# Kernel optimization log

Hardware: AMD Instinct MI355X
Metric: run time of the kernel (lower is better)

## Reference

```python
"""Hybrid autoregressive decoder trunk: 4 interleaved post-norm (DeepNorm) layers.

Layer i uses token mixer (i mod 3): 0 = multi-scale causal pooling mixer (PoolFormer style),
1 = forgetting attention (FoX), 2 = RG-LRU recurrent block (Hawk/Griffin). Every layer is
followed by a gated MLP with a causal depthwise width-3 convolution (ConvFFN).
Each sub-layer: x <- LayerNorm(alpha * x + sublayer(x)), alpha = (2*DEPTH)^(1/4).

Input  x: (BATCH, SEQ, D_MODEL) float32
Output  : (BATCH, SEQ, D_MODEL)
"""
import jax, jax.numpy as jnp
from jax import lax

D_MODEL = 2048
BATCH = 8
SEQ = 2048
DEPTH = 4

N_MIXERS = 3
POOL_WINDOWS = (2, 4, 8, 16)
POOL_GROUPS = len(POOL_WINDOWS)
POOL_GROUP = D_MODEL // POOL_GROUPS
N_HEADS = 16
HEAD_DIM = D_MODEL // N_HEADS
Q_BLOCK = 128
D_RNN = D_MODEL
RNN_HEADS = 16
RNN_BLOCK = D_RNN // RNN_HEADS
CONV_WIDTH = 4
LRU_C = 8.0
D_FF = 5632
FFN_CONV_WIDTH = 3
LN_EPS = 1e-5
ALPHA = (2.0 * DEPTH) ** 0.25
BETA = (8.0 * DEPTH) ** -0.25
N_POOL_LAYERS = (DEPTH + 2) // 3
N_ATTN_LAYERS = (DEPTH + 1) // 3
N_REC_LAYERS = DEPTH // 3


def layer_norm(x, g, b):
    xf = x.astype(jnp.float32)
    mu = jnp.mean(xf, axis=-1, keepdims=True)
    var = jnp.mean(jnp.square(xf - mu), axis=-1, keepdims=True)
    y = (xf - mu) * lax.rsqrt(var + LN_EPS)
    return (y * g.astype(jnp.float32) + b.astype(jnp.float32)).astype(x.dtype)


def causal_depthwise_conv(x, w, b):
    K = w.shape[0]
    S = x.shape[1]
    xp = jnp.pad(x, ((0, 0), (K - 1, 0), (0, 0)))
    out = b
    for k in range(K):
        out = out + xp[:, k:k + S] * w[k]
    return out


def pool_mixer(x, w, scale):
    B, S, _ = x.shape
    cs = jnp.cumsum(x.astype(jnp.float32), axis=1)
    pos = jnp.arange(1, S + 1, dtype=jnp.float32)[:, None]
    groups = []
    for g, win in enumerate(POOL_WINDOWS):
        sl = slice(g * POOL_GROUP, (g + 1) * POOL_GROUP)
        c = cs[..., sl]
        lag = jnp.pad(c, ((0, 0), (win, 0), (0, 0)))[:, :S]
        mean = (c - lag) / jnp.minimum(pos, float(win))
        groups.append(mean - x[..., sl].astype(jnp.float32))
    d = jnp.stack(groups, axis=2).astype(x.dtype)
    y = jnp.einsum('bsgc,gcd->bsgd', d, w).reshape(B, S, D_MODEL)
    return y * scale


def fox_attention(x, w_in, b_f, w_o):
    B, S, _ = x.shape
    proj = x @ w_in
    def heads(t):
        return t.reshape(B, S, N_HEADS, HEAD_DIM).transpose(0, 2, 1, 3)
    q = heads(proj[..., :D_MODEL])
    k = heads(proj[..., D_MODEL:2 * D_MODEL])
    v = heads(proj[..., 2 * D_MODEL:3 * D_MODEL])
    log_f = jax.nn.log_sigmoid((proj[..., 3 * D_MODEL:] + b_f).astype(jnp.float32))
    c = jnp.cumsum(log_f, axis=1).transpose(0, 2, 1)
    scale = HEAD_DIM ** -0.5
    outs = []
    for blk in range(S // Q_BLOCK):
        q0 = blk * Q_BLOCK
        q1 = q0 + Q_BLOCK
        qb = q[:, :, q0:q1]
        kb = k[:, :, :q1]
        vb = v[:, :, :q1]
        s = jnp.einsum('bhqd,bhkd->bhqk', qb, kb).astype(jnp.float32) * scale
        s = s + c[:, :, q0:q1, None] - c[:, :, None, :q1]
        mask = jnp.arange(q0, q1)[:, None] >= jnp.arange(q1)[None, :]
        s = jnp.where(mask, s, -jnp.inf)
        p = jax.nn.softmax(s, axis=-1).astype(v.dtype)
        outs.append(jnp.einsum('bhqk,bhkd->bhqd', p, vb))
    o = jnp.concatenate(outs, axis=2).transpose(0, 2, 1, 3).reshape(B, S, D_MODEL)
    return o @ w_o


def rglru_block(x, w_in, conv_w, conv_b, w_a, b_a, w_i, b_i, lam, w_o):
    B, S, _ = x.shape
    u = x @ w_in
    xb = u[..., :D_RNN]
    gate = jax.nn.gelu(u[..., D_RNN:], approximate=True)
    xb = causal_depthwise_conv(xb, conv_w, conv_b)
    xh = xb.reshape(B, S, RNN_HEADS, RNN_BLOCK)
    r_gate = jax.nn.sigmoid(jnp.einsum('bshc,hcd->bshd', xh, w_a).reshape(B, S, D_RNN) + b_a)
    i_gate = jax.nn.sigmoid(jnp.einsum('bshc,hcd->bshd', xh, w_i).reshape(B, S, D_RNN) + b_i)
    log_a = -LRU_C * r_gate.astype(jnp.float32) * jax.nn.softplus(-lam.astype(jnp.float32))
    a = jnp.exp(log_a)
    mult = jnp.sqrt(-jnp.expm1(2.0 * log_a))
    mult = mult.at[:, 0].set(1.0)
    bterm = mult * (i_gate * xb).astype(jnp.float32)

    def combine(left, right):
        a1, b1 = left
        a2, b2 = right
        return a1 * a2, a2 * b1 + b2

    _, h = lax.associative_scan(combine, (a, bterm), axis=1)
    y = h.astype(x.dtype) * gate
    return y @ w_o


def conv_ffn(x, w_up, conv_w, conv_b, w_down):
    h = causal_depthwise_conv(x @ w_up, conv_w, conv_b)
    g = h[..., :D_FF]
    v = h[..., D_FF:]
    return (jax.nn.silu(g) * v) @ w_down


def setup_inputs(seed: int = 0) -> dict:
    key = jax.random.key(seed)
    ks = jax.random.split(key, 24)

    def nrm(k, shape, s):
        return jax.random.normal(k, shape, jnp.float32) * s

    D = D_MODEL
    x = nrm(ks[0], (BATCH, SEQ, D), 1.0)
    pool_w = nrm(ks[1], (N_POOL_LAYERS, POOL_GROUPS, POOL_GROUP, POOL_GROUP), BETA * POOL_GROUP ** -0.5)
    pool_scale = 1.0 + nrm(ks[2], (N_POOL_LAYERS, D), 0.1)
    w_qk = nrm(ks[3], (N_ATTN_LAYERS, D, 2 * D), D ** -0.5)
    w_v = nrm(ks[4], (N_ATTN_LAYERS, D, D), BETA * D ** -0.5)
    w_f = nrm(ks[5], (N_ATTN_LAYERS, D, N_HEADS), D ** -0.5)
    attn_w_in = jnp.concatenate([w_qk, w_v, w_f], axis=-1)
    attn_b_f = 2.0 + nrm(ks[6], (N_ATTN_LAYERS, N_HEADS), 0.5)
    attn_w_o = nrm(ks[7], (N_ATTN_LAYERS, D, D), BETA * D ** -0.5)
    rec_w_in = nrm(ks[8], (N_REC_LAYERS, D, 2 * D_RNN), D ** -0.5)
    rec_conv_w = nrm(ks[9], (N_REC_LAYERS, CONV_WIDTH, D_RNN), CONV_WIDTH ** -0.5)
    rec_conv_b = nrm(ks[10], (N_REC_LAYERS, D_RNN), 0.01)
    rec_w_a = nrm(ks[11], (N_REC_LAYERS, RNN_HEADS, RNN_BLOCK, RNN_BLOCK), RNN_BLOCK ** -0.5)
    rec_b_a = nrm(ks[12], (N_REC_LAYERS, D_RNN), 0.01)
    rec_w_i = nrm(ks[13], (N_REC_LAYERS, RNN_HEADS, RNN_BLOCK, RNN_BLOCK), RNN_BLOCK ** -0.5)
    rec_b_i = nrm(ks[14], (N_REC_LAYERS, D_RNN), 0.01)
    a_c = jax.random.uniform(ks[15], (N_REC_LAYERS, D_RNN), jnp.float32, 0.9, 0.999)
    sig = a_c ** (1.0 / LRU_C)
    rec_lam = jnp.log(sig) - jnp.log1p(-sig)
    rec_w_o = nrm(ks[16], (N_REC_LAYERS, D_RNN, D), BETA * D_RNN ** -0.5)
    ln_g = 1.0 + nrm(ks[17], (DEPTH, 2, D), 0.05)
    ln_b = nrm(ks[18], (DEPTH, 2, D), 0.02)
    ffn_w_up = nrm(ks[19], (DEPTH, D, 2 * D_FF), D ** -0.5)
    ffn_conv_w = nrm(ks[20], (DEPTH, FFN_CONV_WIDTH, 2 * D_FF), FFN_CONV_WIDTH ** -0.5)
    ffn_conv_b = nrm(ks[21], (DEPTH, 2 * D_FF), 0.01)
    ffn_w_down = nrm(ks[22], (DEPTH, D_FF, D), BETA * D_FF ** -0.5)
    return {"x": x, "pool_w": pool_w, "pool_scale": pool_scale,
            "attn_w_in": attn_w_in, "attn_b_f": attn_b_f, "attn_w_o": attn_w_o,
            "rec_w_in": rec_w_in, "rec_conv_w": rec_conv_w, "rec_conv_b": rec_conv_b,
            "rec_w_a": rec_w_a, "rec_b_a": rec_b_a, "rec_w_i": rec_w_i, "rec_b_i": rec_b_i,
            "rec_lam": rec_lam, "rec_w_o": rec_w_o, "ln_g": ln_g, "ln_b": ln_b,
            "ffn_w_up": ffn_w_up, "ffn_conv_w": ffn_conv_w, "ffn_conv_b": ffn_conv_b,
            "ffn_w_down": ffn_w_down}


def reference(x, pool_w, pool_scale, attn_w_in, attn_b_f, attn_w_o, rec_w_in, rec_conv_w, rec_conv_b,
              rec_w_a, rec_b_a, rec_w_i, rec_b_i, rec_lam, rec_w_o, ln_g, ln_b,
              ffn_w_up, ffn_conv_w, ffn_conv_b, ffn_w_down):
    for layer in range(DEPTH):
        kind = layer % N_MIXERS
        j = layer // N_MIXERS
        if kind == 0:
            m = pool_mixer(x, pool_w[j], pool_scale[j])
        elif kind == 1:
            m = fox_attention(x, attn_w_in[j], attn_b_f[j], attn_w_o[j])
        else:
            m = rglru_block(x, rec_w_in[j], rec_conv_w[j], rec_conv_b[j], rec_w_a[j], rec_b_a[j],
                            rec_w_i[j], rec_b_i[j], rec_lam[j], rec_w_o[j])
        x = layer_norm(ALPHA * x + m, ln_g[layer, 0], ln_b[layer, 0])
        f = conv_ffn(x, ffn_w_up[layer], ffn_conv_w[layer], ffn_conv_b[layer], ffn_w_down[layer])
        x = layer_norm(ALPHA * x + f, ln_g[layer, 1], ln_b[layer, 1])
    return x
```

## Files before the change

### kernel.hip

```cpp
#include <hip/hip_runtime.h>
#include <hip/hip_bf16.h>
#include <hip/hip_cooperative_groups.h>
#include <cstdio>
#include <cstdint>
namespace cg = cooperative_groups;

#ifndef MK_MULTI
#define MK_MULTI 0
#endif

#define LAS __attribute__((address_space(3)))
typedef unsigned short bf16_t;
typedef short bf16x8 __attribute__((ext_vector_type(8)));
typedef short s16x4 __attribute__((ext_vector_type(4)));
typedef float f32x2 __attribute__((ext_vector_type(2)));
typedef float f32x4 __attribute__((ext_vector_type(4)));
typedef float f32x16 __attribute__((ext_vector_type(16)));
typedef unsigned u32x2 __attribute__((ext_vector_type(2)));
typedef unsigned u32x4 __attribute__((ext_vector_type(4)));

constexpr int NB = 8, SEQ = 2048, DM = 2048, T = NB * SEQ, FF = 5632, FF2 = 2 * FF, NH = 16;
constexpr float LN_EPS = 1e-5f;
constexpr float ALPHA = 1.681792830507429f;
constexpr int NQKV = 6400;
// ... 76 lines not shown
#define PG8_SCHED __builtin_amdgcn_sched_barrier(0)
#define PG8_ABASE(u) ((const char*)g.A + ((size_t)((u).pn / g.tpg) * g.a_gs) * 2 + (size_t)(u).pm * 2 * hstepA)
#define PG8_BBASE(u) ((const char*)g.Bt + (size_t)(u).pn * 2 * hstepB)
    Unit cur, nxt; int ui = 0;
    if (!S.next(0, cur)) return;
    f32x4 acc[2][2][4][2];
#pragma unroll
    for (int a = 0; a < 2; ++a)
#pragma unroll
        for (int b = 0; b < 2; ++b)
#pragma unroll
            for (int m = 0; m < 4; ++m)
#pragma unroll
                for (int n = 0; n < 2; ++n) acc[a][b][m][n] = (f32x4){0.f, 0.f, 0.f, 0.f};
    bf16x8 At[4][2], B0[2][2], B1[2][2];
    const char* cA = PG8_ABASE(cur); const char* cB = PG8_BBASE(cur);
    PG8_STAGE(PG8_SB(0, 0), cB, voffB); PG8_STAGE(PG8_SA(0, 0), cA, voffA); PG8_STAGE(PG8_SB(0, 1), cB + hstepB, voffB); PG8_STAGE(PG8_SA(0, 1), cA + hstepA, voffA);
    if (wr == 1) PG8_BAR;
    PG8_WAIT_V(4); PG8_BAR;
    PG8_STAGE(PG8_SB(1, 0), cB + kstep, voffB); PG8_STAGE(PG8_SA(1, 0), cA + kstep, voffA); PG8_STAGE(PG8_SB(1, 1), cB + hstepB + kstep, voffB);
    PG8_WAIT_V(6); PG8_BAR;
    for (;;) {
        const bool has_next = S.next(ui + 1, nxt);
        const char* nA = has_next ? PG8_ABASE(nxt) : cA; const char* nB = has_next ? PG8_BBASE(nxt) : cB;
        for (int t = 0; t < nt; t += 2) {
            const bool last = (t == nt - 2);
            const char* a1 = cA + (size_t)(t + 1) * kstep;
            const char* a2 = last ? nA : cA + (size_t)(t + 2) * kstep; const char* b2 = last ? nB : cB + (size_t)(t + 2) * kstep;
            const char* a3 = a2 + kstep; const char* b3 = b2 + kstep;
            PG8_LDB(B0, 0, 0); PG8_SCHED; PG8_LDA(At, 0, 0); PG8_STAGE(PG8_SA(1, 1), a1 + hstepA, voffA);
            PG8_WAIT_L(8); PG8_BAR; PG8_WAIT_L(0); PG8_MMA(0, 0, At, B0); PG8_BAR; PG8_SCHED;
            PG8_LDB(B1, 0, 1); PG8_STAGE(PG8_SB(0, 0), b2, voffB);
            PG8_BAR; PG8_WAIT_L(0); PG8_MMA(0, 1, At, B1); PG8_BAR;
            PG8_LDA(At, 0, 1); PG8_STAGE(PG8_SA(0, 0), a2, voffA);
            PG8_BAR; PG8_WAIT_L(0); PG8_MMA(1, 0, At, B0); PG8_BAR; PG8_SCHED;
            PG8_STAGE(PG8_SB(0, 1), b2 + hstepB, voffB);
            PG8_WAIT_V(6); PG8_BAR; PG8_MMA(1, 1, At, B1); PG8_BAR;
            PG8_LDB(B0, 1, 0); PG8_SCHED; PG8_LDA(At, 1, 0); PG8_STAGE(PG8_SA(0, 1), a2 + hstepA, voffA);
            PG8_WAIT_L(8); PG8_BAR; PG8_WAIT_L(0); PG8_MMA(0, 0, At, B0); PG8_BAR; PG8_SCHED;
            PG8_LDB(B1, 1, 1); PG8_STAGE(PG8_SB(1, 0), b3, voffB);
            PG8_BAR; PG8_WAIT_L(0); PG8_MMA(0, 1, At, B1); PG8_BAR;
            PG8_LDA(At, 1, 1); PG8_STAGE(PG8_SA(1, 0), a3, voffA);
            PG8_BAR; PG8_WAIT_L(0); PG8_MMA(1, 0, At, B0); PG8_BAR; PG8_SCHED;
            PG8_STAGE(PG8_SB(1, 1), b3 + hstepB, voffB);
            PG8_WAIT_V(6); PG8_BAR; PG8_MMA(1, 1, At, B1); PG8_BAR;
        }
        E(acc, cur, wr, wc, fr, fq);
        if (!has_next) break;
#pragma unroll
        for (int a = 0; a < 2; ++a)
#pragma unroll
            for (int b = 0; b < 2; ++b)
#pragma unroll
                for (int m = 0; m < 4; ++m)
#pragma unroll
                    for (int n = 0; n < 2; ++n) acc[a][b][m][n] = (f32x4){0.f, 0.f, 0.f, 0.f};
        cur = nxt; cA = nA; cB = nB; ++ui;
    }
    PG8_WAIT_V(0);
    if (wr == 0) PG8_BAR;
    PG8_BAR;
#undef PG8_SA
#undef PG8_SB
#undef PG8_STAGE
#undef PG8_LDA
#undef PG8_LDB
#undef PG8_MMA
#undef PG8_WAIT_V
#undef PG8_WAIT_L
#undef PG8_BAR
#undef PG8_SCHED
#undef PG8_ABASE
#undef PG8_BBASE
}


struct EpiRes {
    static constexpr bool PERM = true;
    const float* R; float* Y; const float* cs; const float* pst; const float* pg; const float* pb;
    __device__ __forceinline__ void operator()(const f32x4 (&acc)[2][2][4][2], const Unit& u, int wr, int wc, int fr, int fq) const {
        asm volatile("" : "+v"(fr), "+v"(fq));
        const int urow = u.pm * BM + wr * 64, ucol = u.pn * BM + wc * 32;
        const unsigned l4 = (unsigned)(fr * DM + 8 * fq) * 4u, ls = (unsigned)fr * 8u, lc = (unsigned)fq * 32u;
        f32x4 ra0[2], ra1[2], rb0[2], rb1[2]; f32x2 sa[2], sb[2];
        f32x4 g0 = {1.f, 1.f, 1.f, 1.f}, g1 = g0, b0 = {0.f, 0.f, 0.f, 0.f}, b1 = b0, c0 = g0, c1v = g0;
#define ER_LOAD(r0, r1, sv, ai, bj, mh) do { _Pragma("unroll") for (int mm = 0; mm < 2; ++mm) { const int m = 2 * (mh) + mm; const size_t uo = (size_t)(urow + (ai) * HALF + m * 16) * DM + ucol + (bj) * HALF; \
            const char* rp = (const char*)(R + uo) + l4; r0[mm] = *(const f32x4*)rp; r1[mm] = *(const f32x4*)(rp + 16); \
            sv[mm] = pst ? *(const f32x2*)((const char*)(pst + (size_t)(urow + (ai) * HALF + m * 16) * 2) + ls) : (f32x2){0.f, 1.f}; } } while (0)
#define ER_COLS(bj) do { const int cu = ucol + (bj) * HALF; \
            if (pst) { const char* gp = (const char*)(pg + cu) + lc; const char* bp = (const char*)(pb + cu) + lc; \
                g0 = *(const f32x4*)gp; g1 = *(const f32x4*)(gp + 16); b0 = *(const f32x4*)bp; b1 = *(const f32x4*)(bp + 16); } \
            if (cs) { const char* cp = (const char*)(cs + cu) + lc; c0 = *(const f32x4*)cp; c1v = *(const f32x4*)(cp + 16); } } while (0)
#define ER_PROC(r0, r1, sv, ai, bj, mh) do { const int cu = ucol + (bj) * HALF; \
            _Pragma("unroll") for (int mm = 0; mm < 2; ++mm) { const int m = 2 * (mh) + mm; const size_t uo = (size_t)(urow + (ai) * HALF + m * 16) * DM + cu; \
                f32x4 q0 = r0[mm], q1 = r1[mm]; \
                if (pst) { q0 = (q0 - sv[mm].x) * sv[mm].y * g0 + b0; q1 = (q1 - sv[mm].x) * sv[mm].y * g1 + b1; } \
                char* yp = (char*)(Y + uo) + l4; \
                *(f32x4*)yp = q0 * ALPHA + acc[ai][bj][m][0] * c0; *(f32x4*)(yp + 16) = q1 * ALPHA + acc[ai][bj][m][1] * c1v; } } while (0)
        ER_COLS(0);
        ER_LOAD(ra0, ra1, sa, 0, 0, 0); asm volatile("" ::: "memory");
        ER_LOAD(rb0, rb1, sb, 0, 0, 1); asm volatile("" ::: "memory");
        ER_PROC(ra0, ra1, sa, 0, 0, 0); asm volatile("" ::: "memory");
        ER_LOAD(ra0, ra1, sa, 1, 0, 0); asm volatile("" ::: "memory");
        ER_PROC(rb0, rb1, sb, 0, 0, 1); asm volatile("" ::: "memory");
        ER_LOAD(rb0, rb1, sb, 1, 0, 1); asm volatile("" ::: "memory");
        ER_PROC(ra0, ra1, sa, 1, 0, 0); asm volatile("" ::: "memory");
        ER_LOAD(ra0, ra1, sa, 0, 1, 0); asm volatile("" ::: "memory");
        ER_PROC(rb0, rb1, sb, 1, 0, 1); asm volatile("" ::: "memory");
        ER_COLS(1); asm volatile("" ::: "memory");
        ER_LOAD(rb0, rb1, sb, 0, 1, 1); asm volatile("" ::: "memory");
        ER_PROC(ra0, ra1, sa, 0, 1, 0); asm volatile("" ::: "memory");
        ER_LOAD(ra0, ra1, sa, 1, 1, 0); asm volatile("" ::: "memory");
        ER_PROC(rb0, rb1, sb, 0, 1, 1); asm volatile("" ::: "memory");
        ER_LOAD(rb0, rb1, sb, 1, 1, 1); asm volatile("" ::: "memory");
        ER_PROC(ra0, ra1, sa, 1, 1, 0); asm volatile("" ::: "memory");
        ER_PROC(rb0, rb1, sb, 1, 1, 1); asm volatile("" ::: "memory");
#undef ER_LOAD
#undef ER_COLS
#undef ER_PROC
    }
};

__device__ __forceinline__ float gelu_tanh(float x) {
    const float u = 0.7978845608028654f * (x + 0.044715f * x * x * x);
    const float e = __expf(2.f * u);
    const float th = 1.f - 2.f * __builtin_amdgcn_rcpf(1.f + e);
    return 0.5f * x * (1.f + th);
}

struct EpiGen {
    static constexpr bool PERM = true;
    bf16_t* O; int ldc; int mode; float* FG;
    __device__ __forceinline__ void operator()(const f32x4 (&acc)[2][2][4][2], const Unit& u, int wr, int wc, int fr, int fq) const {
        asm volatile("" : "+v"(fr), "+v"(fq));
        const int row0 = u.pm * BM + wr * 64 + fr; const int pn = u.pn;
        bf16_t* base = O; int ld = ldc; int colt = pn * BM; bool act = false;
        if (mode == 1) {
            if (pn == 24) {
                if (wc == 0 && fq < 2) {
#pragma unroll
                    for (int ai = 0; ai < 2; ++ai)
#pragma unroll
                        for (int m = 0; m < 4; ++m) { float* p = FG + (size_t)(row0 + ai * HALF + m * 16) * 16 + 8 * fq;
                            *(f32x4*)p = acc[ai][0][m][0]; *(f32x4*)(p + 4) = acc[ai][0][m][1]; }
                }
                return;
            }
            base = O + (size_t)(pn >> 3) * ((size_t)T * DM); colt = (pn & 7) * BM;
        } else if (mode == 2) {
            base = O + (size_t)(pn >> 3) * ((size_t)T * DM); colt = (pn & 7) * BM; act = (pn >= 8);
        }
        const int col0 = colt + wc * 32 + 8 * fq;
#pragma unroll
        for (int ai = 0; ai < 2; ++ai)
#pragma unroll
            for (int m = 0; m < 4; ++m) { bf16_t* rowp = base + (size_t)(row0 + ai * HALF + m * 16) * ld + col0;
#pragma unroll
                for (int bj = 0; bj < 2; ++bj) { f32x4 v0 = acc[ai][bj][m][0], v1 = acc[ai][bj][m][1];
                    if (act) {
#pragma unroll
                        for (int j = 0; j < 4; ++j) { v0[j] = gelu_tanh(v0[j]); v1[j] = gelu_tanh(v1[j]); } }
                    u32x4 w; w.x = cvt_pk_bf16(v0[0], v0[1]); w.y = cvt_pk_bf16(v0[2], v0[3]); w.z = cvt_pk_bf16(v1[0], v1[1]); w.w = cvt_pk_bf16(v1[2], v1[3]);
                    *(u32x4*)(rowp + bj * HALF) = w; } }
    }
};

struct EpiGates {
    static constexpr bool PERM = false;
    const float* b_a; const float* b_i; const float* SP; const bf16_t* XBC; bf16_t* LA; bf16_t* BTb;
    __device__ __forceinline__ void operator()(const f32x4 (&acc)[2][2][4][2], const Unit& u, int wr, int wc, int fr, int fq) const {
        asm volatile("" : "+v"(fr), "+v"(fq));
        const int row0 = u.pm * BM + wr * 64 + fr, ch0 = u.pn * 128 + wc * 32 + 4 * fq;
#pragma unroll
        for (int n = 0; n < 2; ++n) {
            const f32x4 ba = *(const f32x4*)(b_a + ch0 + 16 * n), bi = *(const f32x4*)(b_i + ch0 + 16 * n), sp = *(const f32x4*)(SP + ch0 + 16 * n);
#pragma unroll
            for (int ai = 0; ai < 2; ++ai)
#pragma unroll
                for (int m = 0; m < 4; ++m) { const int t = row0 + ai * HALF + m * 16; const bool first = (t & (SEQ - 1)) == 0;
                    const size_t off = (size_t)t * DM + ch0 + 16 * n;
                    const u32x2 xw = *(const u32x2*)(XBC + off); const float xb[4] = {bf_lo(xw.x), bf_hi(xw.x), bf_lo(xw.y), bf_hi(xw.y)};
                    f32x4 av, bv;
#pragma unroll
                    for (int j = 0; j < 4; ++j) {
                        const float r = __builtin_amdgcn_rcpf(1.f + __expf(-(acc[ai][0][m][n][j] + ba[j])));
                        const float ig = __builtin_amdgcn_rcpf(1.f + __expf(-(acc[ai][1][m][n][j] + bi[j])));
                        const float la = -8.f * r * sp[j];
                        const float a = __expf(la);
                        const float z = 2.f * la;
                        const float ser = -z * (1.f + 0.5f * z * (1.f + (1.f / 3.f) * z * (1.f + 0.25f * z)));
                        const float em = (z > -0.1f) ? ser : (1.f - a * a);
                        const float mult = first ? 1.f : sqrtf(em);
                        av[j] = la; bv[j] = mult * ig * xb[j]; }
                    u32x2 wa, wb; wa.x = cvt_pk_bf16(av[0], av[1]); wa.y = cvt_pk_bf16(av[2], av[3]); wb.x = cvt_pk_bf16(bv[0], bv[1]); wb.y = cvt_pk_bf16(bv[2], bv[3]);
                    *(u32x2*)(LA + off) = wa; *(u32x2*)(BTb + off) = wb;
                    asm volatile("" ::: "memory"); }
        }
    }
};
}

namespace att {
// ... 208 lines not shown
}
__device__ __forceinline__ void attn_phase(char* lds, const bf16* Q, const bf16* K, const bf16* V, bf16* O, const float* FG, const float* b_f) {
    float* bias_l = (float*)(lds + 131072);
    const int G = my_grid(), total = 512;
    const int bx = my_bid(); const int vid = (G % 8 == 0) ? (bx % 8) * (G / 8) + bx / 8 : bx;
    int L = vid; if (L >= total) return;
    int bh = L >> 2, x = L & 3, pass = 0, slot = 0;
    BlockRef cur = mkref(bh, x, Q, K, V, O);
    fox_bias(bias_l, bias_l + 2 * SEQ, FG, b_f, bh >> 4, bh & 15);
    if (L + G < total) { const int b2 = (L + G) >> 2; fox_bias(bias_l + SEQ, bias_l + 2 * SEQ, FG, b_f, b2 >> 4, b2 & 15); }
    Seam S;
    prime(cur, lds, S);
    for (;;) {
        const bool more_pass = pass == 0, more_item = (L + G < total) && slot == 0, last = !more_pass && !more_item;
        int bhn = bh, xn = x, passn = 1, Ln = L;
        if (!more_pass) { passn = 0; Ln = more_item ? L + G : L; bhn = Ln >> 2; xn = Ln & 3; }
        const BlockRef nxt = last ? cur : mkref(bhn, passn ? 7 - xn : xn, Q, K, V, O);
        block(cur, nxt, lds, S, bias_l + slot * SEQ);
        if (last) break;
        if (!more_pass) slot = 1;
        cur = nxt; bh = bhn; x = xn; pass = passn; L = Ln;
    }
}
}

__device__ __forceinline__ void convT(float* tile, const float* src, int K, int Nsrc, int Ndst, bf16_t* dst, int rot) {
    const int tid = my_tid(), G = my_grid();
    const int ntn = Ndst / 128, ntk = K / 128, ntiles = ntn * ntk;
    for (int ti = (my_bid() + rot) % G; ti < ntiles; ti += G) {
        const int tk = ti / ntn, tn = ti % ntn;
        const int c4 = (tid & 31) * 4, n = tn * 128 + c4;
        f32x4 v[8];
#pragma unroll
        for (int i = 0; i < 8; ++i) { const int k = (tid >> 5) + 16 * i;
            v[i] = (n < Nsrc) ? *(const f32x4*)(src + (size_t)(tk * 128 + k) * Nsrc + n) : (f32x4){0.f, 0.f, 0.f, 0.f}; }
#pragma unroll
        for (int i = 0; i < 8; ++i) { const int k = (tid >> 5) + 16 * i; *(f32x4*)(tile + k * 132 + c4) = v[i]; }
        __syncthreads();
        const int nn = tid & 127, kg0 = tid >> 7;
#pragma unroll
        for (int j = 0; j < 4; ++j) { const int kg = kg0 + 4 * j; const float* tp = tile + (kg * 8) * 132 + nn;
            u32x4 w; w.x = cvt_pk_bf16(tp[0], tp[132]); w.y = cvt_pk_bf16(tp[2 * 132], tp[3 * 132]); w.z = cvt_pk_bf16(tp[4 * 132], tp[5 * 132]); w.w = cvt_pk_bf16(tp[6 * 132], tp[7 * 132]);
            *(u32x4*)(dst + (size_t)(tn * 128 + nn) * K + tk * 128 + kg * 8) = w; }
        __syncthreads();
    }
}
__device__ __forceinline__ void conv_gates(const float* w_a, const float* w_i, bf16_t* dst) {
    const int n = 4096 * 256;
    for (int i = my_bid() * 512 + my_tid(); i < n; i += my_grid() * 512) {
        const int k = i & 255, row = i >> 8, h = row >> 8, gate = (row >> 7) & 1, d = row & 127;
        float v = 0.f;
        if ((k >> 7) == (h & 1)) v = (gate ? w_i : w_a)[((size_t)h * 128 + (k & 127)) * 128 + d];
        dst[i] = (bf16_t)(cvt_pk_bf16(v, 0.f) & 0xffffu);
    }
}

__device__ __forceinline__ void pool_diff(const float* X, bf16_t* DB) {
    const int nitems = NB * 64 * 512;
    for (int item = my_bid() * 512 + my_tid(); item < nitems; item += my_grid() * 512) {
        const int c4 = item & 511, tc = (item >> 9) & 63, b = item >> 15;
        const int win = 2 << (c4 >> 7), t0 = tc * 32;
        const float* xp = X + (size_t)b * SEQ * DM + c4 * 4;
        bf16_t* dp = DB + (size_t)b * SEQ * DM + c4 * 4;
        f32x4 s = {0.f, 0.f, 0.f, 0.f};
        int ts = t0 - win; if (ts < 0) ts = 0;
        for (int t = ts; t < t0; ++t) s += *(const f32x4*)(xp + (size_t)t * DM);
#pragma unroll 8
        for (int t = t0; t < t0 + 32; ++t) {
            const f32x4 v = *(const f32x4*)(xp + (size_t)t * DM);
            f32x4 old = {0.f, 0.f, 0.f, 0.f};
            if (t - win >= 0) old = *(const f32x4*)(xp + (size_t)(t - win) * DM);
            s += v - old;
            const int cnt = (t + 1 < win) ? t + 1 : win;
            const float inv = 1.0f / (float)cnt;
            const f32x4 d = s * inv - v;
            u32x2 w; w.x = cvt_pk_bf16(d[0], d[1]); w.y = cvt_pk_bf16(d[2], d[3]);
            *(u32x2*)(dp + (size_t)t * DM) = w;
        }
    }
}

__device__ __forceinline__ void ln_phase(float* Y, const float* g, const float* bta, bf16_t* XBFp, float* st, bool inplace) {
    const int wid = my_tid() >> 6, lane = my_tid() & 63;
    for (int row = my_bid() * 8 + wid; row < T; row += my_grid() * 8) {
        float* yp = Y + (size_t)row * DM;
        f32x4 v[8];
#pragma unroll
        for (int i = 0; i < 8; ++i) v[i] = *(const f32x4*)(yp + (i * 64 + lane) * 4);
        float s = 0.f;
#pragma unroll
        for (int i = 0; i < 8; ++i) s += (v[i][0] + v[i][1]) + (v[i][2] + v[i][3]);
#pragma unroll
        for (int o = 32; o >= 1; o >>= 1) s += __shfl_xor(s, o);
        const float mean = s * (1.0f / DM);
        float q = 0.f;
#pragma unroll
        for (int i = 0; i < 8; ++i) { const f32x4 d = v[i] - mean; q += (d[0] * d[0] + d[1] * d[1]) + (d[2] * d[2] + d[3] * d[3]); }
#pragma unroll
        for (int o = 32; o >= 1; o >>= 1) q += __shfl_xor(q, o);
        const float rstd = 1.0f / sqrtf(q * (1.0f / DM) + LN_EPS);
        if (lane == 0) *(f32x2*)(st + (size_t)row * 2) = (f32x2){mean, rstd};
#pragma unroll
        for (int i = 0; i < 8; ++i) { const int c = (i * 64 + lane) * 4;
            const f32x4 gg = *(const f32x4*)(g + c), bb = *(const f32x4*)(bta + c);
            const f32x4 y = (v[i] - mean) * rstd * gg + bb;
            if (inplace) *(f32x4*)(yp + c) = y;
            u32x2 w; w.x = cvt_pk_bf16(y[0], y[1]); w.y = cvt_pk_bf16(y[2], y[3]);
            *(u32x2*)(XBFp + (size_t)row * DM + c) = w; }
    }
}

__device__ __forceinline__ void unpack8(const u32x4 w, float* f) {
    f[0] = bf_lo(w.x); f[1] = bf_hi(w.x); f[2] = bf_lo(w.y); f[3] = bf_hi(w.y); f[4] = bf_lo(w.z); f[5] = bf_hi(w.z); f[6] = bf_lo(w.w); f[7] = bf_hi(w.w);
}
__device__ __forceinline__ void convgate_phase(const bf16_t* H, const float* cw, const float* cb, bf16_t* ACT) {
    constexpr int CL = 92, NCH = (SEQ + CL - 1) / CL;
    const int nf8 = FF / 8, nitems = NB * NCH * nf8;
    for (int item = my_bid() * 512 + my_tid(); item < nitems; item += my_grid() * 512) {
        const int f8 = item % nf8, rest = item / nf8, tc = rest % NCH, b = rest / NCH;
        const int f = f8 * 8, t0 = tc * CL, t1 = (t0 + CL < SEQ) ? t0 + CL : SEQ;
        float wg[3][8], wv[3][8], bg[8], bv[8];
#pragma unroll
        for (int k = 0; k < 3; ++k)
#pragma unroll
            for (int h = 0; h < 2; ++h) { const f32x4 a = *(const f32x4*)(cw + (size_t)k * FF2 + f + 4 * h), c = *(const f32x4*)(cw + (size_t)k * FF2 + FF + f + 4 * h);
#pragma unroll
                for (int j = 0; j < 4; ++j) { wg[k][4 * h + j] = a[j]; wv[k][4 * h + j] = c[j]; } }
#pragma unroll
        for (int h = 0; h < 2; ++h) { const f32x4 a = *(const f32x4*)(cb + f + 4 * h), c = *(const f32x4*)(cb + FF + f + 4 * h);
#pragma unroll
            for (int j = 0; j < 4; ++j) { bg[4 * h + j] = a[j]; bv[4 * h + j] = c[j]; } }
        const bf16_t* hp = H + (size_t)b * SEQ * FF2 + f;
        bf16_t* ap = ACT + (size_t)b * SEQ * FF + f;
        float g1[8], g2[8], v1[8], v2[8];
        if (t0 == 0) {
#pragma unroll
            for (int j = 0; j < 8; ++j) { g1[j] = 0.f; g2[j] = 0.f; v1[j] = 0.f; v2[j] = 0.f; }
        } else {
            unpack8(*(const u32x4*)(hp + (size_t)(t0 - 1) * FF2), g1); unpack8(*(const u32x4*)(hp + (size_t)(t0 - 2) * FF2), g2);
            unpack8(*(const u32x4*)(hp + (size_t)(t0 - 1) * FF2 + FF), v1); unpack8(*(const u32x4*)(hp + (size_t)(t0 - 2) * FF2 + FF), v2);
        }
#pragma unroll 4
        for (int t = t0; t < t1; ++t) {
            float g0[8], v0[8];
            unpack8(*(const u32x4*)(hp + (size_t)t * FF2), g0); unpack8(*(const u32x4*)(hp + (size_t)t * FF2 + FF), v0);
            float o[8];
#pragma unroll
            for (int j = 0; j < 8; ++j) {
                const float gg = bg[j] + wg[0][j] * g2[j] + wg[1][j] * g1[j] + wg[2][j] * g0[j];
                const float vv = bv[j] + wv[0][j] * v2[j] + wv[1][j] * v1[j] + wv[2][j] * v0[j];
                o[j] = gg * __builtin_amdgcn_rcpf(1.f + __expf(-gg)) * vv;
                g2[j] = g1[j]; g1[j] = g0[j]; v2[j] = v1[j]; v1[j] = v0[j];
            }
            u32x4 w; w.x = cvt_pk_bf16(o[0], o[1]); w.y = cvt_pk_bf16(o[2], o[3]); w.z = cvt_pk_bf16(o[4], o[5]); w.w = cvt_pk_bf16(o[6], o[7]);
            *(u32x4*)(ap + (size_t)t * FF) = w;
        }
    }
}
__device__ __forceinline__ void conv4_phase(const bf16_t* XBR, const float* cw, const float* cb, bf16_t* XBC) {
    const int nitems = NB * 64 * 256;
    for (int item = my_bid() * 512 + my_tid(); item < nitems; item += my_grid() * 512) {
        const int c8 = item & 255, tc = (item >> 8) & 63, b = item >> 14;
        const int c = c8 * 8, t0 = tc * 32;
        float w[4][8], bb[8];
#pragma unroll
        for (int k = 0; k < 4; ++k)
#pragma unroll
            for (int h = 0; h < 2; ++h) { const f32x4 a = *(const f32x4*)(cw + (size_t)k * DM + c + 4 * h);
#pragma unroll
                for (int j = 0; j < 4; ++j) w[k][4 * h + j] = a[j]; }
#pragma unroll
        for (int h = 0; h < 2; ++h) { const f32x4 a = *(const f32x4*)(cb + c + 4 * h);
#pragma unroll
            for (int j = 0; j < 4; ++j) bb[4 * h + j] = a[j]; }
        const bf16_t* xp = XBR + (size_t)b * SEQ * DM + c;
        bf16_t* op = XBC + (size_t)b * SEQ * DM + c;
        float x1[8], x2[8], x3[8];
        if (t0 == 0) {
#pragma unroll
            for (int j = 0; j < 8; ++j) { x1[j] = 0.f; x2[j] = 0.f; x3[j] = 0.f; }
        } else {
            unpack8(*(const u32x4*)(xp + (size_t)(t0 - 1) * DM), x1); unpack8(*(const u32x4*)(xp + (size_t)(t0 - 2) * DM), x2); unpack8(*(const u32x4*)(xp + (size_t)(t0 - 3) * DM), x3);
        }
#pragma unroll 4
        for (int t = t0; t < t0 + 32; ++t) {
            float x0[8]; unpack8(*(const u32x4*)(xp + (size_t)t * DM), x0);
            float o[8];
#pragma unroll
            for (int j = 0; j < 8; ++j) { o[j] = bb[j] + w[0][j] * x3[j] + w[1][j] * x2[j] + w[2][j] * x1[j] + w[3][j] * x0[j]; x3[j] = x2[j]; x2[j] = x1[j]; x1[j] = x0[j]; }
            u32x4 wv; wv.x = cvt_pk_bf16(o[0], o[1]); wv.y = cvt_pk_bf16(o[2], o[3]); wv.z = cvt_pk_bf16(o[4], o[5]); wv.w = cvt_pk_bf16(o[6], o[7]);
            *(u32x4*)(op + (size_t)t * DM) = wv;
// ... 41 lines not shown
#define XB_TOP      3328
#define XB_TOPGEN   3392
#define XCD_BAR_WORDS 3456
#define XB_SPIN_CAP (1u << 18)
__device__ __forceinline__ unsigned xb_ld(unsigned* p)              { return __hip_atomic_load(p, __ATOMIC_RELAXED, __HIP_MEMORY_SCOPE_AGENT); }
__device__ __forceinline__ unsigned xb_add(unsigned* p, unsigned v) { return __hip_atomic_fetch_add(p, v, __ATOMIC_RELAXED, __HIP_MEMORY_SCOPE_AGENT); }
__device__ __forceinline__ unsigned xb_xcc_id() { return (unsigned)__builtin_amdgcn_s_getreg((3 << 11) | 20) & 0xFu; }
#define XB_SPIN(cond, bar) do { unsigned _sp = 0; while (cond) { __builtin_amdgcn_s_sleep(1); \
    if ((++_sp & 255u) == 0u) { if (xb_ld(&(bar)[XB_TMO])) break; if (_sp > XB_SPIN_CAP) { atomicAdd(&(bar)[XB_TMO], 1u); break; } } } } while (0)
struct XcdBarrier { unsigned* bar; unsigned x; volatile LAS unsigned* st; };
__device__ __forceinline__ XcdBarrier xcd_barrier_post(unsigned* bar, volatile LAS unsigned* st) {
    XcdBarrier b; b.bar = bar; b.x = xb_xcc_id(); b.st = st;
    if (threadIdx.x == 0) (void)xb_add(&bar[XB_XCNT(b.x)], 1u);
    return b;
}
__device__ __forceinline__ void xcd_barrier_complete(unsigned* bar, unsigned x, unsigned& nloc, unsigned& nx) {
    const unsigned G = gridDim.x * gridDim.y * gridDim.z;
    unsigned sum, cnt, mine, sp = 0u;
    for (;;) {
        sum = 0u; cnt = 0u; mine = 0u;
#pragma unroll
        for (unsigned j = 0; j < 16; ++j) { const unsigned c = xb_ld(&bar[XB_XCNT(j)]); sum += c; cnt += (c > 0u) ? 1u : 0u; mine = (j == x) ? c : mine; }
        if (sum == G) break;
        __builtin_amdgcn_s_sleep(1);
        if ((++sp & 255u) == 0u) { if (xb_ld(&bar[XB_TMO])) break; if (sp > XB_SPIN_CAP) { atomicAdd(&bar[XB_TMO], 1u); break; } }
    }
    nloc = mine > 0u ? mine : 1u; nx = cnt > 0u ? cnt : 1u;
}
__device__ __forceinline__ void xcd_barrier(const XcdBarrier& b) {
    asm volatile("s_waitcnt vmcnt(0)" ::: "memory");
    __syncthreads();
    if (threadIdx.x == 0) {
        unsigned* bar = b.bar;
        __builtin_amdgcn_s_waitcnt(0);
        unsigned nloc = b.st[0], nx = b.st[1];
        if (nloc == 0u) { xcd_barrier_complete(bar, b.x, nloc, nx); b.st[0] = nloc; b.st[1] = nx; }
        const unsigned old = xb_add(&bar[XB_XSUB(b.x)], 1u);
        const unsigned gen = old / nloc;
        if (old + 1u == (gen + 1u) * nloc) {
            __builtin_amdgcn_fence(__ATOMIC_RELEASE, "agent");
            asm volatile("s_waitcnt vmcnt(0)" ::: "memory");
            const unsigned og = xb_add(&bar[XB_TOP], 1u);
            const unsigned tg = og / nx;
            if (og + 1u == (tg + 1u) * nx) xb_add(&bar[XB_TOPGEN], 1u);
            else XB_SPIN(xb_ld(&bar[XB_TOPGEN]) == tg, bar);
            __builtin_amdgcn_fence(__ATOMIC_ACQUIRE, "agent");
            xb_add(&bar[XB_XGEN(b.x)], 1u);
            asm volatile("s_waitcnt vmcnt(0)" ::: "memory");
        } else {
            XB_SPIN(xb_ld(&bar[XB_XGEN(b.x)]) == gen, bar);
            __builtin_amdgcn_fence(__ATOMIC_ACQUIRE, "agent");
            asm volatile("s_waitcnt vmcnt(0)" ::: "memory");
        }
    }
    __syncthreads();
}

struct Params { const float* in[21]; float* out; unsigned char* ws; int ph_lo, ph_hi; };

__global__ void __launch_bounds__(512) mega(Params p) {
    extern __shared__ __attribute__((aligned(16))) unsigned char smem[];
    cg::grid_group grid = cg::this_grid();
    LAS unsigned char* lds = (LAS unsigned char*)smem;
    unsigned char* ws = p.ws;
    const int G = gridDim.x;
    const float* x_in = p.in[0];
    bf16_t* W_UP = (bf16_t*)(ws + WS_WUP); bf16_t* W_DN = (bf16_t*)(ws + WS_WDN); bf16_t* W_POOL = (bf16_t*)(ws + WS_WPOOL);
    bf16_t* W_AIN = (bf16_t*)(ws + WS_WAIN); bf16_t* W_AO = (bf16_t*)(ws + WS_WAO); bf16_t* W_RIN = (bf16_t*)(ws + WS_WRIN);
    bf16_t* W_RG = (bf16_t*)(ws + WS_WRG); bf16_t* W_RO = (bf16_t*)(ws + WS_WRO);
    float* XB = (float*)(ws + WS_XB); bf16_t* XBF = (bf16_t*)(ws + WS_XBF);
    bf16_t* Hb = (bf16_t*)(ws + WS_H); bf16_t* ACTb = (bf16_t*)(ws + WS_ACT);
    float* SPb = (float*)(ws + WS_SP); float* STS = (float*)(ws + WS_ST); float* FG = (float*)(ws + WS_FG); float* CP = (float*)(ws + WS_CP); float* CH = (float*)(ws + WS_CH);
    bf16_t* DB = Hb;
    bf16_t* Qb = Hb; bf16_t* Kb = (bf16_t*)(ws + WS_H + TD2); bf16_t* Vb = (bf16_t*)(ws + WS_H + 2 * TD2); bf16_t* Ob = ACTb;
    bf16_t* XBR = Hb; bf16_t* GATE = (bf16_t*)(ws + WS_H + TD2); bf16_t* XBC = (bf16_t*)(ws + WS_H + 2 * TD2); bf16_t* BTb = (bf16_t*)(ws + WS_H + 3 * TD2);
    bf16_t* LA = (bf16_t*)(ws + WS_ACT); bf16_t* YG = Hb;

    volatile LAS unsigned* xst = (volatile LAS unsigned*)(lds + 131072 + 16384 + 32);
    if (threadIdx.x == 0) { xst[0] = 0u; xst[1] = 0u; }
    __syncthreads();
    XcdBarrier xbar; xbar.bar = (unsigned*)(ws + WS_BAR); xbar.x = 0; xbar.st = xst;
    if (!MK_MULTI) xbar = xcd_barrier_post((unsigned*)(ws + WS_BAR), xst);
    int ph = 0; const int lo = p.ph_lo, hi = p.ph_hi;
#define RUN(...) do { if (ph >= lo && ph < hi) { __VA_ARGS__; if (ph + 1 < hi) { if (ph == lo) grid.sync(); else xcd_barrier(xbar); } } ++ph; } while (0)

    RUN({
        float* tile = (float*)smem;
        for (int l = 0; l < 4; ++l) convT(tile, p.in[17] + (size_t)l * DM * FF2, DM, FF2, FF2, W_UP + (size_t)l * FF2 * DM, l * 64);
        for (int l = 0; l < 4; ++l) convT(tile, p.in[20] + (size_t)l * FF * DM, FF, DM, DM, W_DN + (size_t)l * DM * FF, l * 64 + 32);
        for (int lg = 0; lg < 8; ++lg) convT(tile, p.in[1] + (size_t)lg * 512 * 512, 512, 512, 512, W_POOL + (size_t)lg * 512 * 512, lg * 16);
        convT(tile, p.in[3], DM, 3 * DM + NH, NQKV, W_AIN, 128);
        convT(tile, p.in[5], DM, DM, DM, W_AO, 160);
        convT(tile, p.in[6], DM, 2 * DM, 2 * DM, W_RIN, 192);
        convT(tile, p.in[14], DM, DM, DM, W_RO, 224);
        conv_gates(p.in[9], p.in[11], W_RG);
        for (int i = my_bid() * 512 + my_tid(); i < DM; i += G * 512) SPb[i] = log1pf(__expf(-p.in[13][i]));
        pool_diff(x_in, DB);
    });

    const float* R = x_in;
    int s = 0;
    for (int layer = 0; layer < 4; ++layer) {
        const int kind = layer % 3;
        pg8::Gemm gm;
        const float* cs = nullptr;
        if (kind == 0) {
            const int j = layer / 3;
            if (layer > 0) RUN({ pool_diff(R, DB); });
            gm = pg8::Gemm{DB, W_POOL + (size_t)j * DM * 512, 512, DM, 512, 2, 512}; cs = p.in[2] + (size_t)j * DM;
        } else if (kind == 1) {
            RUN({ pg8::Gemm g{XBF, W_AIN, DM, DM, DM, 1 << 20, 0}; pg8::StaticOrder S; S.init(T, NQKV, G, my_bid());
                  pg8::EpiGen E{Qb, DM, 1, FG}; pg8::gemm_phase<pg8::EpiGen>(lds, g, S, E); });
            RUN({ att::attn_phase((char*)smem, Qb, Kb, Vb, Ob, FG, p.in[4]); });
            gm = pg8::Gemm{Ob, W_AO, DM, DM, DM, 1 << 20, 0};
        } else {
            RUN({ pg8::Gemm g{XBF, W_RIN, DM, DM, DM, 1 << 20, 0}; pg8::StaticOrder S; S.init(T, 2 * DM, G, my_bid());
                  pg8::EpiGen E{XBR, DM, 2, nullptr}; pg8::gemm_phase<pg8::EpiGen>(lds, g, S, E); });
            RUN({ conv4_phase(XBR, p.in[7], p.in[8], XBC); });
            RUN({ pg8::Gemm g{XBC, W_RG, 256, DM, 256, 2, 256}; pg8::StaticOrder S; S.init(T, 4096, G, my_bid());
                  pg8::EpiGates E{p.in[10], p.in[12], SPb, XBC, LA, BTb}; pg8::gemm_phase<pg8::EpiGates>(lds, g, S, E); });
            RUN({ scan1_phase(LA, BTb, CP, CH); });
            RUN({ scan2_phase(LA, BTb, CP, CH, GATE, YG); });
            gm = pg8::Gemm{YG, W_RO, DM, DM, DM, 1 << 20, 0};
        }
        for (int sub = 0; sub < 2; ++sub) {
            if (sub == 1) {
                RUN({ pg8::Gemm g{XBF, W_UP + (size_t)layer * FF2 * DM, DM, DM, DM, 1 << 20, 0}; pg8::StaticOrder S; S.init(T, FF2, G, my_bid());
                      pg8::EpiGen E{Hb, FF2, 0, nullptr}; pg8::gemm_phase<pg8::EpiGen>(lds, g, S, E); });
                RUN({ convgate_phase(Hb, p.in[18] + (size_t)layer * 3 * FF2, p.in[19] + (size_t)layer * FF2, ACTb); });
                gm = pg8::Gemm{ACTb, W_DN + (size_t)layer * DM * FF, FF, FF, FF, 1 << 20, 0}; cs = nullptr;
            }
            float* Y = (s & 1) ? p.out : XB;
            const bool rawR = (s == 0 || s == 6);
            RUN({ pg8::StaticOrder S; S.init(T, DM, G, my_bid());
                  pg8::EpiRes E{R, Y, cs, rawR ? nullptr : STS, p.in[15] + (size_t)(s > 0 ? s - 1 : 0) * DM, p.in[16] + (size_t)(s > 0 ? s - 1 : 0) * DM};
                  pg8::gemm_phase<pg8::EpiRes>(lds, gm, S, E); });
            RUN({ ln_phase(Y, p.in[15] + (size_t)s * DM, p.in[16] + (size_t)s * DM, XBF, STS, s == 5 || s == 7); });
            R = Y; ++s;
        }
    }
#undef RUN
}

constexpr int N_PHASES = 1 + 6 + 8 + 11 + 7;

extern "C" void kernel_launch(void* const* d_in, const int* in_sizes, int n_in, void* d_out, int out_size, void* d_ws, size_t ws_size, hipStream_t stream) {
    static int grid = 0;
    if (grid == 0) {
        if (n_in != 21 || out_size != T * DM || ws_size < WS_END) { fprintf(stderr, "kernel_launch: unexpected shapes (n_in %d out %d ws %zu)\n", n_in, out_size, ws_size); grid = -1; return; }
        int dev = 0, cus = 0, per_cu = 0;
        (void)hipGetDevice(&dev);
        if (hipDeviceGetAttribute(&cus, hipDeviceAttributeMultiprocessorCount, dev) != hipSuccess || cus <= 0) cus = 256;
        if (hipFuncSetAttribute((const void*)mega, hipFuncAttributeMaxDynamicSharedMemorySize, LDS_BYTES) != hipSuccess) { fprintf(stderr, "kernel_launch: hipFuncSetAttribute failed\n"); grid = -1; return; }
        if (hipOccupancyMaxActiveBlocksPerMultiprocessor(&per_cu, (const void*)mega, 512, LDS_BYTES) != hipSuccess || per_cu < 1) { fprintf(stderr, "kernel_launch: occupancy query says %d\n", per_cu); per_cu = 1; }
        (void)hipGetLastError();
        grid = cus;
    }
    if (grid < 0) return;
    Params p{};
    for (int i = 0; i < 21; ++i) p.in[i] = (const float*)d_in[i];
    p.out = (float*)d_out; p.ws = (unsigned char*)d_ws;
#if MK_MULTI
    for (int k = 0; k < N_PHASES; ++k) { p.ph_lo = k; p.ph_hi = k + 1; hipLaunchKernelGGL(mega, dim3(grid), dim3(512), LDS_BYTES, stream, p); }
#else
    p.ph_lo = 0; p.ph_hi = N_PHASES;
    (void)hipMemsetAsync((char*)d_ws + WS_BAR, 0, XCD_BAR_WORDS * 4, stream);
    void* args[] = {&p};
// ... 5 lines not shown
```

Before: 7.033 ms.

## Restructure residual epilogue loads, process two LN rows per wave, drop initial grid sync

The residual GEMM epilogue's hand-interleaved load/process macro schedule becomes plain nested loops. Each (ai,bj) block now loads four rows before processing them, giving the compiler freedom to schedule and batch loads. The layernorm phase has each wave handle two rows at once, interleaving their loads and reductions to raise memory-level parallelism. The first-phase grid.sync is replaced by the custom XCD barrier, leaving a never-taken grid.sync guard only to keep cooperative-groups code present. This cuts the heavier cooperative sync cost but raises register pressure in LN and in the epilogue.

```diff
diff --git a/kernel.hip b/kernel.hip
--- a/kernel.hip
+++ b/kernel.hip
@@ -182,42 +182,27 @@
         asm volatile("" : "+v"(fr), "+v"(fq));
         const int urow = u.pm * BM + wr * 64, ucol = u.pn * BM + wc * 32;
         const unsigned l4 = (unsigned)(fr * DM + 8 * fq) * 4u, ls = (unsigned)fr * 8u, lc = (unsigned)fq * 32u;
-        f32x4 ra0[2], ra1[2], rb0[2], rb1[2]; f32x2 sa[2], sb[2];
-        f32x4 g0 = {1.f, 1.f, 1.f, 1.f}, g1 = g0, b0 = {0.f, 0.f, 0.f, 0.f}, b1 = b0, c0 = g0, c1v = g0;
-#define ER_LOAD(r0, r1, sv, ai, bj, mh) do { _Pragma("unroll") for (int mm = 0; mm < 2; ++mm) { const int m = 2 * (mh) + mm; const size_t uo = (size_t)(urow + (ai) * HALF + m * 16) * DM + ucol + (bj) * HALF; \
-            const char* rp = (const char*)(R + uo) + l4; r0[mm] = *(const f32x4*)rp; r1[mm] = *(const f32x4*)(rp + 16); \
-            sv[mm] = pst ? *(const f32x2*)((const char*)(pst + (size_t)(urow + (ai) * HALF + m * 16) * 2) + ls) : (f32x2){0.f, 1.f}; } } while (0)
-#define ER_COLS(bj) do { const int cu = ucol + (bj) * HALF; \
-            if (pst) { const char* gp = (const char*)(pg + cu) + lc; const char* bp = (const char*)(pb + cu) + lc; \
-                g0 = *(const f32x4*)gp; g1 = *(const f32x4*)(gp + 16); b0 = *(const f32x4*)bp; b1 = *(const f32x4*)(bp + 16); } \
-            if (cs) { const char* cp = (const char*)(cs + cu) + lc; c0 = *(const f32x4*)cp; c1v = *(const f32x4*)(cp + 16); } } while (0)
-#define ER_PROC(r0, r1, sv, ai, bj, mh) do { const int cu = ucol + (bj) * HALF; \
-            _Pragma("unroll") for (int mm = 0; mm < 2; ++mm) { const int m = 2 * (mh) + mm; const size_t uo = (size_t)(urow + (ai) * HALF + m * 16) * DM + cu; \
-                f32x4 q0 = r0[mm], q1 = r1[mm]; \
-                if (pst) { q0 = (q0 - sv[mm].x) * sv[mm].y * g0 + b0; q1 = (q1 - sv[mm].x) * sv[mm].y * g1 + b1; } \
-                char* yp = (char*)(Y + uo) + l4; \
-                *(f32x4*)yp = q0 * ALPHA + acc[ai][bj][m][0] * c0; *(f32x4*)(yp + 16) = q1 * ALPHA + acc[ai][bj][m][1] * c1v; } } while (0)
-        ER_COLS(0);
-        ER_LOAD(ra0, ra1, sa, 0, 0, 0); asm volatile("" ::: "memory");
-        ER_LOAD(rb0, rb1, sb, 0, 0, 1); asm volatile("" ::: "memory");
-        ER_PROC(ra0, ra1, sa, 0, 0, 0); asm volatile("" ::: "memory");
-        ER_LOAD(ra0, ra1, sa, 1, 0, 0); asm volatile("" ::: "memory");
-        ER_PROC(rb0, rb1, sb, 0, 0, 1); asm volatile("" ::: "memory");
-        ER_LOAD(rb0, rb1, sb, 1, 0, 1); asm volatile("" ::: "memory");
-        ER_PROC(ra0, ra1, sa, 1, 0, 0); asm volatile("" ::: "memory");
-        ER_LOAD(ra0, ra1, sa, 0, 1, 0); asm volatile("" ::: "memory");
-        ER_PROC(rb0, rb1, sb, 1, 0, 1); asm volatile("" ::: "memory");
-        ER_COLS(1); asm volatile("" ::: "memory");
-        ER_LOAD(rb0, rb1, sb, 0, 1, 1); asm volatile("" ::: "memory");
-        ER_PROC(ra0, ra1, sa, 0, 1, 0); asm volatile("" ::: "memory");
-        ER_LOAD(ra0, ra1, sa, 1, 1, 0); asm volatile("" ::: "memory");
-        ER_PROC(rb0, rb1, sb, 0, 1, 1); asm volatile("" ::: "memory");
-        ER_LOAD(rb0, rb1, sb, 1, 1, 1); asm volatile("" ::: "memory");
-        ER_PROC(ra0, ra1, sa, 1, 1, 0); asm volatile("" ::: "memory");
-        ER_PROC(rb0, rb1, sb, 1, 1, 1); asm volatile("" ::: "memory");
-#undef ER_LOAD
-#undef ER_COLS
-#undef ER_PROC
+#pragma unroll
+        for (int ai = 0; ai < 2; ++ai) {
+#pragma unroll
+            for (int bj = 0; bj < 2; ++bj) { const int cu = ucol + bj * HALF;
+                f32x4 g0 = {1.f, 1.f, 1.f, 1.f}, g1 = g0, b0 = {0.f, 0.f, 0.f, 0.f}, b1 = b0, c0 = g0, c1v = g0;
+                if (pst) { const char* gp = (const char*)(pg + cu) + lc; const char* bp = (const char*)(pb + cu) + lc;
+                    g0 = *(const f32x4*)gp; g1 = *(const f32x4*)(gp + 16); b0 = *(const f32x4*)bp; b1 = *(const f32x4*)(bp + 16); }
+                if (cs) { const char* cp = (const char*)(cs + cu) + lc; c0 = *(const f32x4*)cp; c1v = *(const f32x4*)(cp + 16); }
+                f32x4 r0[4], r1[4]; f32x2 sv[4];
+#pragma unroll
+                for (int m = 0; m < 4; ++m) { const size_t uo = (size_t)(urow + ai * HALF + m * 16) * DM + cu;
+                    const char* rp = (const char*)(R + uo) + l4; r0[m] = *(const f32x4*)rp; r1[m] = *(const f32x4*)(rp + 16);
+                    sv[m] = pst ? *(const f32x2*)((const char*)(pst + (size_t)(urow + ai * HALF + m * 16) * 2) + ls) : (f32x2){0.f, 1.f}; }
+#pragma unroll
+                for (int m = 0; m < 4; ++m) { const size_t uo = (size_t)(urow + ai * HALF + m * 16) * DM + cu;
+                    f32x4 q0 = r0[m], q1 = r1[m];
+                    if (pst) { q0 = (q0 - sv[m].x) * sv[m].y * g0 + b0; q1 = (q1 - sv[m].x) * sv[m].y * g1 + b1; }
+                    char* yp = (char*)(Y + uo) + l4;
+                    *(f32x4*)yp = q0 * ALPHA + acc[ai][bj][m][0] * c0; *(f32x4*)(yp + 16) = q1 * ALPHA + acc[ai][bj][m][1] * c1v; }
+                asm volatile("" ::: "memory"); }
+        }
     }
 };
 
@@ -592,31 +577,36 @@
 
 __device__ __forceinline__ void ln_phase(float* Y, const float* g, const float* bta, bf16_t* XBFp, float* st, bool inplace) {
     const int wid = my_tid() >> 6, lane = my_tid() & 63;
-    for (int row = my_bid() * 8 + wid; row < T; row += my_grid() * 8) {
-        float* yp = Y + (size_t)row * DM;
-        f32x4 v[8];
+    const int nw = my_grid() * 8;
+    for (int row = my_bid() * 8 + wid; row < T; row += 2 * nw) {
+        const int row2 = row + nw; const bool has2 = row2 < T;
+        float* yp = Y + (size_t)row * DM; float* yp2 = Y + (size_t)(has2 ? row2 : row) * DM;
+        f32x4 v[8], v2[8];
 #pragma unroll
         for (int i = 0; i < 8; ++i) v[i] = *(const f32x4*)(yp + (i * 64 + lane) * 4);
-        float s = 0.f;
-#pragma unroll
-        for (int i = 0; i < 8; ++i) s += (v[i][0] + v[i][1]) + (v[i][2] + v[i][3]);
-#pragma unroll
-        for (int o = 32; o >= 1; o >>= 1) s += __shfl_xor(s, o);
-        const float mean = s * (1.0f / DM);
-        float q = 0.f;
-#pragma unroll
-        for (int i = 0; i < 8; ++i) { const f32x4 d = v[i] - mean; q += (d[0] * d[0] + d[1] * d[1]) + (d[2] * d[2] + d[3] * d[3]); }
-#pragma unroll
-        for (int o = 32; o >= 1; o >>= 1) q += __shfl_xor(q, o);
-        const float rstd = 1.0f / sqrtf(q * (1.0f / DM) + LN_EPS);
-        if (lane == 0) *(f32x2*)(st + (size_t)row * 2) = (f32x2){mean, rstd};
+#pragma unroll
+        for (int i = 0; i < 8; ++i) v2[i] = *(const f32x4*)(yp2 + (i * 64 + lane) * 4);
+        float s = 0.f, s2 = 0.f;
+#pragma unroll
+        for (int i = 0; i < 8; ++i) { s += (v[i][0] + v[i][1]) + (v[i][2] + v[i][3]); s2 += (v2[i][0] + v2[i][1]) + (v2[i][2] + v2[i][3]); }
+#pragma unroll
+        for (int o = 32; o >= 1; o >>= 1) { s += __shfl_xor(s, o); s2 += __shfl_xor(s2, o); }
+        const float mean = s * (1.0f / DM), mean2 = s2 * (1.0f / DM);
+        float q = 0.f, q2 = 0.f;
+#pragma unroll
+        for (int i = 0; i < 8; ++i) { const f32x4 d = v[i] - mean, d2 = v2[i] - mean2; q += (d[0] * d[0] + d[1] * d[1]) + (d[2] * d[2] + d[3] * d[3]); q2 += (d2[0] * d2[0] + d2[1] * d2[1]) + (d2[2] * d2[2] + d2[3] * d2[3]); }
+#pragma unroll
+        for (int o = 32; o >= 1; o >>= 1) { q += __shfl_xor(q, o); q2 += __shfl_xor(q2, o); }
+        const float rstd = 1.0f / sqrtf(q * (1.0f / DM) + LN_EPS), rstd2 = 1.0f / sqrtf(q2 * (1.0f / DM) + LN_EPS);
+        if (lane == 0) { *(f32x2*)(st + (size_t)row * 2) = (f32x2){mean, rstd}; if (has2) *(f32x2*)(st + (size_t)row2 * 2) = (f32x2){mean2, rstd2}; }
 #pragma unroll
         for (int i = 0; i < 8; ++i) { const int c = (i * 64 + lane) * 4;
             const f32x4 gg = *(const f32x4*)(g + c), bb = *(const f32x4*)(bta + c);
-            const f32x4 y = (v[i] - mean) * rstd * gg + bb;
-            if (inplace) *(f32x4*)(yp + c) = y;
+            const f32x4 y = (v[i] - mean) * rstd * gg + bb, y2 = (v2[i] - mean2) * rstd2 * gg + bb;
+            if (inplace) { *(f32x4*)(yp + c) = y; if (has2) *(f32x4*)(yp2 + c) = y2; }
             u32x2 w; w.x = cvt_pk_bf16(y[0], y[1]); w.y = cvt_pk_bf16(y[2], y[3]);
-            *(u32x2*)(XBFp + (size_t)row * DM + c) = w; }
+            *(u32x2*)(XBFp + (size_t)row * DM + c) = w;
+            if (has2) { u32x2 w2; w2.x = cvt_pk_bf16(y2[0], y2[1]); w2.y = cvt_pk_bf16(y2[2], y2[3]); *(u32x2*)(XBFp + (size_t)row2 * DM + c) = w2; } }
     }
 }
 
@@ -824,7 +814,8 @@
     XcdBarrier xbar; xbar.bar = (unsigned*)(ws + WS_BAR); xbar.x = 0; xbar.st = xst;
     if (!MK_MULTI) xbar = xcd_barrier_post((unsigned*)(ws + WS_BAR), xst);
     int ph = 0; const int lo = p.ph_lo, hi = p.ph_hi;
-#define RUN(...) do { if (ph >= lo && ph < hi) { __VA_ARGS__; if (ph + 1 < hi) { if (ph == lo) grid.sync(); else xcd_barrier(xbar); } } ++ph; } while (0)
+    if (hi < 0) grid.sync();
+#define RUN(...) do { if (ph >= lo && ph < hi) { __VA_ARGS__; if (ph + 1 < hi) xcd_barrier(xbar); } ++ph; } while (0)
 
     RUN({
         float* tile = (float*)smem;
```

After: 6.965 ms. No clear change (-1.0%).
